# Optimization experiments

Measured on AMD Instinct MI355X. Metric: run time of the kernel, lower is better.

Reference implementation:

```python
import math
import jax
import jax.numpy as jnp
from jax import lax
import numpy as np

D_MODEL = 1024
BATCH = 8
SEQ = 8192
DEPTH = 2

HEAD_DIM = 64
MIX_HALF = D_MODEL // 2
GLA_HEADS = MIX_HALF // HEAD_DIM
FOX_HEADS = MIX_HALF // HEAD_DIM
GLA_RANK = 16
GLA_TAU = 16.0
GLA_CHUNK = 64
FOX_BLOCK = 128
S5_GROUP_WIDTH = 16
S5_GROUPS = MIX_HALF // S5_GROUP_WIDTH
S5_STATE = 64
S5_CHUNK = 128
SGU_GROUPS = 8
SGU_GROUP_WIDTH = MIX_HALF // SGU_GROUPS
SGU_CHUNK = 128
D_FF = 4 * D_MODEL
N_EVEN = (DEPTH + 1) // 2
N_ODD = DEPTH // 2
EPS = 1e-6
EVEN_SIZES = (MIX_HALF, MIX_HALF, MIX_HALF, MIX_HALF, GLA_RANK, MIX_HALF, MIX_HALF, MIX_HALF, FOX_HEADS)
EVEN_SPLITS = tuple(int(v) for v in np.cumsum(EVEN_SIZES)[:-1])
EVEN_WIDTH = int(sum(EVEN_SIZES))
ODD_WIDTH = 3 * MIX_HALF


def _rms(x):
    x = x.astype(jnp.float32)
    return x * lax.rsqrt(jnp.mean(x * x, axis=-1, keepdims=True) + EPS)


def _gla(q, k, v, log_a):
    B, S, H, Dh = q.shape
    n = S // GLA_CHUNK

    def chunks(t):
        return t.astype(jnp.float32).reshape(B, n, GLA_CHUNK, H, Dh).transpose(1, 0, 3, 2, 4)

    q = q.astype(jnp.float32) * (Dh ** -0.5)
    mask = jnp.tril(jnp.ones((GLA_CHUNK, GLA_CHUNK), dtype=bool))

    def step(state, inp):
        qc, kc, vc, lc = inp
        bc = jnp.cumsum(lc, axis=2)
        o_inter = jnp.einsum('bhtk,bhkv->bhtv', qc * jnp.exp(bc), state)
        diff = bc[:, :, :, None, :] - bc[:, :, None, :, :]
        decay = jnp.exp(jnp.where(mask[:, :, None], diff, -jnp.inf))
        scores = jnp.einsum('bhtk,bhtsk,bhsk->bhts', qc, decay, kc)
        o = o_inter + jnp.einsum('bhts,bhsv->bhtv', scores, vc)
        b_last = bc[:, :, -1:, :]
        state = (jnp.exp(b_last[:, :, 0, :])[..., None] * state
                 + jnp.einsum('bhsk,bhsv->bhkv', kc * jnp.exp(b_last - bc), vc))
        return state, o

    state0 = jnp.zeros((B, H, Dh, Dh), jnp.float32)
    _, o = lax.scan(step, state0, (chunks(q), chunks(k), chunks(v), chunks(log_a)))
    return o.transpose(1, 0, 3, 2, 4).reshape(B, S, H, Dh)


def _fox(q, k, v, f_logit, q_gain, k_gain):
    B, S, H, Dh = q.shape
    q = (_rms(q) * q_gain).transpose(0, 2, 1, 3)
    k = (_rms(k) * k_gain).transpose(0, 2, 1, 3)
    v = v.astype(jnp.float32).transpose(0, 2, 1, 3)
    cum = jnp.cumsum(jax.nn.log_sigmoid(f_logit.astype(jnp.float32)), axis=1).transpose(0, 2, 1)
    nb = S // FOX_BLOCK
    qb = q.reshape(B, H, nb, FOX_BLOCK, Dh).transpose(2, 0, 1, 3, 4)
    cb = cum.reshape(B, H, nb, FOX_BLOCK).transpose(2, 0, 1, 3)
    pos = jnp.arange(S, dtype=jnp.int32)
    pb = pos.reshape(nb, FOX_BLOCK)
    scale = Dh ** -0.5

    def block(args):
        qi, ci, pi = args
        logits = (jnp.einsum('bhqd,bhkd->bhqk', qi, k) * scale
                  + ci[..., None] - cum[:, :, None, :])
        logits = jnp.where(pi[:, None] >= pos[None, :], logits, -jnp.inf)
        return jnp.einsum('bhqk,bhkd->bhqd', jax.nn.softmax(logits, axis=-1), v)

    out = lax.map(block, (qb, cb, pb))
    return out.transpose(1, 0, 3, 2, 4).reshape(B, S, H, Dh)


def _ssm_combine(e1, e2):
    a1r, a1i, b1r, b1i = e1
    a2r, a2i, b2r, b2i = e2
    return (a2r * a1r - a2i * a1i,
            a2r * a1i + a2i * a1r,
            a2r * b1r - a2i * b1i + b2r,
            a2r * b1i + a2i * b1r + b2i)


def _s5(u, lam_re, lam_im, log_dt, b_re, b_im, c_re, c_im, d_skip):
    B, S, _ = u.shape
    f32 = jnp.float32
    lam_re, lam_im, b_re, b_im, c_re, c_im, d_skip = (
        t.astype(f32) for t in (lam_re, lam_im, b_re, b_im, c_re, c_im, d_skip))
    dt = jnp.exp(log_dt.astype(f32))[:, None]
    mag = jnp.exp(lam_re * dt)
    ang = lam_im * dt
    abar_re = mag * jnp.cos(ang)
    abar_im = mag * jnp.sin(ang)
    den = lam_re * lam_re + lam_im * lam_im
    coef_re = ((abar_re - 1.0) * lam_re + abar_im * lam_im) / den
    coef_im = (abar_im * lam_re - (abar_re - 1.0) * lam_im) / den
    bbar_re = coef_re[..., None] * b_re - coef_im[..., None] * b_im
    bbar_im = coef_re[..., None] * b_im + coef_im[..., None] * b_re
    n = S // S5_CHUNK
    uc = u.astype(f32).reshape(B, n, S5_CHUNK, S5_GROUPS, S5_GROUP_WIDTH).transpose(1, 0, 2, 3, 4)

    def step(carry, u_chunk):
        x_re0, x_im0 = carry
        bu_re = jnp.einsum('bcgi,gpi->bcgp', u_chunk, bbar_re)
        bu_im = jnp.einsum('bcgi,gpi->bcgp', u_chunk, bbar_im)
        a_re = jnp.broadcast_to(abar_re, bu_re.shape)
        a_im = jnp.broadcast_to(abar_im, bu_re.shape)
        acc_re, acc_im, x_re, x_im = lax.associative_scan(
            _ssm_combine, (a_re, a_im, bu_re, bu_im), axis=1)
        x_re = x_re + acc_re * x_re0[:, None] - acc_im * x_im0[:, None]
        x_im = x_im + acc_re * x_im0[:, None] + acc_im * x_re0[:, None]
        y = (jnp.einsum('bcgp,gip->bcgi', x_re, c_re)
             - jnp.einsum('bcgp,gip->bcgi', x_im, c_im)
             + d_skip * u_chunk)
        return (x_re[:, -1], x_im[:, -1]), y

    zeros = jnp.zeros((B, S5_GROUPS, S5_STATE), f32)
    _, y = lax.scan(step, (zeros, zeros), uc)
    return y.transpose(1, 0, 2, 3, 4).reshape(B, S, MIX_HALF)


def _sgu(z, ln_gain, ln_bias, w_s, b_s):
    B, S, _ = z.shape
    z = jax.nn.gelu(z.astype(jnp.float32))
    u, v = z[..., :MIX_HALF], z[..., MIX_HALF:]
    mu = jnp.mean(v, axis=-1, keepdims=True)
    var = jnp.mean(jnp.square(v - mu), axis=-1, keepdims=True)
    v = (v - mu) * lax.rsqrt(var + EPS) * ln_gain + ln_bias
    n = S // SGU_CHUNK
    v = v.reshape(B, n, SGU_CHUNK, SGU_GROUPS, SGU_GROUP_WIDTH)
    mask = jnp.tril(jnp.ones((SGU_CHUNK, SGU_CHUNK), dtype=bool))
    w = jnp.where(mask[None], w_s.astype(jnp.float32), 0.0)
    mixed = jnp.einsum('gts,bnsgc->bntgc', w, v) + b_s.astype(jnp.float32).T[None, None, :, :, None]
    return u * mixed.reshape(B, S, MIX_HALF)


def _even_mixer(h, w_in, w_out, w_lr, b_lr, gla_gain, b_f, q_gain, k_gain):
    B, S, _ = h.shape
    proj = jnp.einsum('bsd,de->bse', h, w_in)
    gq, gk, gv, gg, glr, fq, fk, fv, ff = jnp.split(proj, EVEN_SPLITS, axis=-1)

    def heads(t):
        return t.reshape(B, S, -1, HEAD_DIM)

    log_a = jax.nn.log_sigmoid((jnp.einsum('bsr,re->bse', glr, w_lr) + b_lr).astype(jnp.float32)) / GLA_TAU
    o_gla = _gla(heads(gq), heads(gk), heads(gv), heads(log_a))
    o_gla = _rms(o_gla) * gla_gain * jax.nn.silu(heads(gg).astype(jnp.float32))
    o_fox = _fox(heads(fq), heads(fk), heads(fv), ff + b_f, q_gain, k_gain)
    mixed = jnp.concatenate([o_gla.reshape(B, S, -1), o_fox.reshape(B, S, -1)], axis=-1)
    return jnp.einsum('bse,ed->bsd', mixed.astype(h.dtype), w_out)


def _odd_mixer(h, w_in, w_out, lam_re, lam_im, log_dt, b_re, b_im, c_re, c_im, d_skip,
               w_glu, b_glu, ln_gain, ln_bias, w_s, b_s):
    proj = jnp.einsum('bsd,de->bse', h, w_in)
    s5_in, sgu_z = proj[..., :MIX_HALF], proj[..., MIX_HALF:]
    y = jax.nn.gelu(_s5(s5_in, lam_re, lam_im, log_dt, b_re, b_im, c_re, c_im, d_skip))
    y = y * jax.nn.sigmoid(jnp.einsum('bse,ef->bsf', y, w_glu.astype(jnp.float32)) + b_glu)
    y_sgu = _sgu(sgu_z, ln_gain, ln_bias, w_s, b_s)
    mixed = jnp.concatenate([y, y_sgu], axis=-1)
    return jnp.einsum('bse,ed->bsd', mixed.astype(h.dtype), w_out)


def setup_inputs(seed: int = 0) -> dict:
    key = jax.random.key(seed)
    ks = jax.random.split(key, 30)
    f32 = jnp.float32

    def nrm(k, shape, scale):
        return jax.random.normal(k, shape, f32) * scale

    n_idx = jnp.arange(S5_STATE, dtype=f32)
    return {
        "x": nrm(ks[0], (BATCH, SEQ, D_MODEL), 1.0),
        "c": nrm(ks[1], (BATCH, D_MODEL), 1.0),
        "ada_w": nrm(ks[2], (DEPTH, D_MODEL, 6 * D_MODEL), D_MODEL ** -0.5),
        "ada_b": nrm(ks[3], (DEPTH, 6 * D_MODEL), 0.01),
        "even_w_in": nrm(ks[4], (N_EVEN, D_MODEL, EVEN_WIDTH), D_MODEL ** -0.5),
        "even_w_out": nrm(ks[5], (N_EVEN, D_MODEL, D_MODEL), D_MODEL ** -0.5),
        "gla_w_lr": nrm(ks[6], (N_EVEN, GLA_RANK, MIX_HALF), GLA_RANK ** -0.5),
        "gla_b_lr": nrm(ks[7], (N_EVEN, MIX_HALF), 0.01),
        "gla_gain": 1.0 + nrm(ks[8], (N_EVEN, GLA_HEADS, HEAD_DIM), 0.01),
        "fox_b_f": nrm(ks[9], (N_EVEN, FOX_HEADS), 0.01),
        "fox_q_gain": 1.0 + nrm(ks[10], (N_EVEN, FOX_HEADS, HEAD_DIM), 0.01),
        "fox_k_gain": 1.0 + nrm(ks[11], (N_EVEN, FOX_HEADS, HEAD_DIM), 0.01),
        "odd_w_in": nrm(ks[12], (N_ODD, D_MODEL, ODD_WIDTH), D_MODEL ** -0.5),
        "odd_w_out": nrm(ks[13], (N_ODD, D_MODEL, D_MODEL), D_MODEL ** -0.5),
        "s5_lam_re": -0.5 + nrm(ks[14], (N_ODD, S5_GROUPS, S5_STATE), 0.01),
        "s5_lam_im": jnp.pi * n_idx + nrm(ks[15], (N_ODD, S5_GROUPS, S5_STATE), 0.01),
        "s5_log_dt": jax.random.uniform(ks[16], (N_ODD, S5_GROUPS), f32,
                                        minval=math.log(1e-3), maxval=math.log(1e-1)),
        "s5_b_re": nrm(ks[17], (N_ODD, S5_GROUPS, S5_STATE, S5_GROUP_WIDTH), (2 * S5_GROUP_WIDTH) ** -0.5),
        "s5_b_im": nrm(ks[18], (N_ODD, S5_GROUPS, S5_STATE, S5_GROUP_WIDTH), (2 * S5_GROUP_WIDTH) ** -0.5),
        "s5_c_re": nrm(ks[19], (N_ODD, S5_GROUPS, S5_GROUP_WIDTH, S5_STATE), (2 * S5_STATE) ** -0.5),
        "s5_c_im": nrm(ks[20], (N_ODD, S5_GROUPS, S5_GROUP_WIDTH, S5_STATE), (2 * S5_STATE) ** -0.5),
        "s5_d": nrm(ks[21], (N_ODD, S5_GROUPS, S5_GROUP_WIDTH), 1.0),
        "s5_w_glu": nrm(ks[22], (N_ODD, MIX_HALF, MIX_HALF), MIX_HALF ** -0.5),
        "s5_b_glu": nrm(ks[23], (N_ODD, MIX_HALF), 0.01),
        "sgu_ln_gain": 1.0 + nrm(ks[24], (N_ODD, MIX_HALF), 0.01),
        "sgu_ln_bias": nrm(ks[25], (N_ODD, MIX_HALF), 0.01),
        "sgu_w_s": nrm(ks[26], (N_ODD, SGU_GROUPS, SGU_CHUNK, SGU_CHUNK), SGU_CHUNK ** -0.5),
        "sgu_b_s": 1.0 + nrm(ks[27], (N_ODD, SGU_GROUPS, SGU_CHUNK), 0.01),
        "mlp_w1": nrm(ks[28], (DEPTH, D_MODEL, D_FF), D_MODEL ** -0.5),
        "mlp_w2": nrm(ks[29], (DEPTH, D_FF, D_MODEL), D_FF ** -0.5),
    }


def reference(x, c, ada_w, ada_b, even_w_in, even_w_out, gla_w_lr, gla_b_lr, gla_gain,
              fox_b_f, fox_q_gain, fox_k_gain, odd_w_in, odd_w_out, s5_lam_re, s5_lam_im,
# ... rest of the reference not shown
```

## Files before the change

kernel.hip:

```cpp
#include <hip/hip_runtime.h>
#include <hip/hip_cooperative_groups.h>
#include <cstdio>
namespace cg = cooperative_groups;

#define LAS __attribute__((address_space(3)))
#define GAS __attribute__((address_space(1)))
typedef unsigned short bf16_t;
typedef short bf16x8 __attribute__((ext_vector_type(8)));
typedef short bf16x4 __attribute__((ext_vector_type(4)));
typedef float f32x4 __attribute__((ext_vector_type(4)));
typedef float f32x2 __attribute__((ext_vector_type(2)));
typedef unsigned u32x4 __attribute__((ext_vector_type(4)));
typedef unsigned u32x2 __attribute__((ext_vector_type(2)));

constexpr int T = 65536, SEQ = 8192, D = 1024, FFD = 4096;
constexpr int LD0 = 3840, LD1 = 1536;
constexpr int C_GQ = 0, C_GK = 512, C_GV = 1024, C_GG = 1536, C_FQ = 2048, C_FK = 2560, C_FV = 3072, C_LR = 3584, C_FF = 3600;
constexpr float EPS = 1e-6f;
constexpr size_t MiB = 1u << 20;
constexpr size_t WS_CTL = 0, WS_WIN0 = 2 * MiB, WS_WOUT0 = 10 * MiB, WS_W1_0 = 12 * MiB, WS_W2_0 = 20 * MiB, WS_WIN1 = 28 * MiB, WS_WOUT1 = 31 * MiB,
                 WS_WGLU = 33 * MiB, WS_W1_1 = 34 * MiB, WS_W2_1 = 42 * MiB, WS_WSB = 50 * MiB, WS_MOD = 51 * MiB, WS_S5P = 52 * MiB, WS_CUM = 53 * MiB,
                 WS_H = 64 * MiB, WS_MIX = 192 * MiB, WS_BIG = 320 * MiB, WS_WB0 = 832 * MiB, WS_WB1 = 896 * MiB, WS_WB2 = 920 * MiB, WS_END = 984 * MiB;
constexpr size_t WS_PRM = 56 * MiB, WS_ROWSS = 57 * MiB  , WS_SHW = 61 * MiB  , WS_YS5 = WS_BIG + 256 * MiB;
constexpr int PR_WLR = 0, PR_BLR = 8192, PR_GGAIN = 8704, PR_BF = 9216, PR_QG = 9280, PR_KG = 9792, PR_S5D = 10304, PR_BGLU = 10816, PR_LNG = 11328, PR_LNB = 11840, PR_BS = 12352;
// ... 159 lines not shown
#define PG8_LDA(dst, b, h) do { _Pragma("unroll") for (int m = 0; m < 4; ++m) _Pragma("unroll") for (int k = 0; k < 2; ++k) dst[m][k] = *(const LAS bf16x8*)(lds + PG8_SA(b, h) + aoff + m * 2048 + k * 1024); } while (0)
#define PG8_LDB(dst, b, h) do { _Pragma("unroll") for (int n = 0; n < 2; ++n) _Pragma("unroll") for (int k = 0; k < 2; ++k) dst[n][k] = *(const LAS bf16x8*)(lds + PG8_SB(b, h) + boff + n * 2048 + k * 1024); } while (0)
#define PG8_MMA(ai, bj, At, Bt) do { __builtin_amdgcn_s_setprio(1); _Pragma("unroll") for (int m = 0; m < 4; ++m) _Pragma("unroll") for (int n = 0; n < 2; ++n) _Pragma("unroll") for (int k = 0; k < 2; ++k) \
        acc[ai][bj][m][n] = __builtin_amdgcn_mfma_f32_16x16x32_bf16(Bt[n][k], At[m][k], acc[ai][bj][m][n], 0, 0, 0); __builtin_amdgcn_s_setprio(0); } while (0)
#define PG8_WAIT_V(n) asm volatile("s_waitcnt vmcnt(" #n ")" ::: "memory")
#define PG8_WAIT_L(n) asm volatile("s_waitcnt lgkmcnt(" #n ")" ::: "memory")
#define PG8_BAR __builtin_amdgcn_s_barrier()
#define PG8_SCHED __builtin_amdgcn_sched_barrier(0)
    Unit cur, nxt; int ui = 0;
    if (!S.next(0, cur)) return;
    f32x4 acc[2][2][4][2];
#pragma unroll
    for (int a = 0; a < 2; ++a)
#pragma unroll
        for (int b = 0; b < 2; ++b)
#pragma unroll
            for (int m = 0; m < 4; ++m)
#pragma unroll
                for (int n = 0; n < 2; ++n) acc[a][b][m][n] = (f32x4){0.f, 0.f, 0.f, 0.f};
    bf16x8 At[4][2], B0[2][2], B1[2][2];
    const char* cA = (const char*)g.A + (size_t)cur.pm * tstep; const char* cB = (const char*)g.Bt + (size_t)cur.pn * tstep + (size_t)(cur.pm >> 5) * g.bbatch;
    PG8_STAGE(PG8_SB(0, 0), cB, voffB); PG8_STAGE(PG8_SA(0, 0), cA, voffA); PG8_STAGE(PG8_SB(0, 1), cB + hstep, voffB); PG8_STAGE(PG8_SA(0, 1), cA + hstep, voffA);
    if (wr == 1) PG8_BAR;
    PG8_WAIT_V(4); PG8_BAR;
    PG8_STAGE(PG8_SB(1, 0), cB + kstep, voffB); PG8_STAGE(PG8_SA(1, 0), cA + kstep, voffA); PG8_STAGE(PG8_SB(1, 1), cB + hstep + kstep, voffB);
    PG8_WAIT_V(6); PG8_BAR;
    for (;;) {
        const bool has_next = S.next(ui + 1, nxt);
        const char* nA = has_next ? (const char*)g.A + (size_t)nxt.pm * tstep : cA; const char* nB = has_next ? (const char*)g.Bt + (size_t)nxt.pn * tstep + (size_t)(nxt.pm >> 5) * g.bbatch : cB;
        for (int t = 0; t < nt; t += 2) {
            const bool last = (t == nt - 2);
            const char* a1 = cA + (size_t)(t + 1) * kstep;
            const char* a2 = last ? nA : cA + (size_t)(t + 2) * kstep; const char* b2 = last ? nB : cB + (size_t)(t + 2) * kstep;
            const char* a3 = a2 + kstep; const char* b3 = b2 + kstep;
            PG8_LDB(B0, 0, 0); PG8_SCHED; PG8_LDA(At, 0, 0); PG8_STAGE(PG8_SA(1, 1), a1 + hstep, voffA);
            PG8_WAIT_L(8); PG8_BAR; PG8_WAIT_L(0); PG8_MMA(0, 0, At, B0); PG8_BAR; PG8_SCHED;
            PG8_LDB(B1, 0, 1); PG8_STAGE(PG8_SB(0, 0), b2, voffB);
            PG8_BAR; PG8_WAIT_L(0); PG8_MMA(0, 1, At, B1); PG8_BAR;
            PG8_LDA(At, 0, 1); PG8_STAGE(PG8_SA(0, 0), a2, voffA);
            PG8_BAR; PG8_WAIT_L(0); PG8_MMA(1, 0, At, B0); PG8_BAR; PG8_SCHED;
            PG8_STAGE(PG8_SB(0, 1), b2 + hstep, voffB);
            PG8_WAIT_V(6); PG8_BAR; PG8_MMA(1, 1, At, B1); PG8_BAR;
            PG8_LDB(B0, 1, 0); PG8_SCHED; PG8_LDA(At, 1, 0); PG8_STAGE(PG8_SA(0, 1), a2 + hstep, voffA);
            PG8_WAIT_L(8); PG8_BAR; PG8_WAIT_L(0); PG8_MMA(0, 0, At, B0); PG8_BAR; PG8_SCHED;
            PG8_LDB(B1, 1, 1); PG8_STAGE(PG8_SB(1, 0), b3, voffB);
            PG8_BAR; PG8_WAIT_L(0); PG8_MMA(0, 1, At, B1); PG8_BAR;
            PG8_LDA(At, 1, 1); PG8_STAGE(PG8_SA(1, 0), a3, voffA);
            PG8_BAR; PG8_WAIT_L(0); PG8_MMA(1, 0, At, B0); PG8_BAR; PG8_SCHED;
            PG8_STAGE(PG8_SB(1, 1), b3 + hstep, voffB);
            PG8_WAIT_V(6); PG8_BAR; PG8_MMA(1, 1, At, B1); PG8_BAR;
        }
        E(acc, cur, wr, wc, fr, fq);
        __builtin_amdgcn_s_waitcnt(0x0F70);
        if (!has_next) break;
#pragma unroll
        for (int a = 0; a < 2; ++a)
#pragma unroll
            for (int b = 0; b < 2; ++b)
#pragma unroll
                for (int m = 0; m < 4; ++m)
#pragma unroll
                    for (int n = 0; n < 2; ++n) acc[a][b][m][n] = (f32x4){0.f, 0.f, 0.f, 0.f};
        cur = nxt; cA = nA; cB = nB; ++ui;
    }
    PG8_WAIT_V(0);
    if (wr == 0) PG8_BAR;
    PG8_BAR;
#undef PG8_SA
#undef PG8_SB
#undef PG8_STAGE
#undef PG8_LDA
#undef PG8_LDB
#undef PG8_MMA
#undef PG8_WAIT_V
#undef PG8_WAIT_L
#undef PG8_BAR
#undef PG8_SCHED
}

}

__device__ __forceinline__ void tr_item(const float* W, int ldw, int ncol0, int K, int nblk, bf16_t* WT, int row_off, LAS float* scr, int item, int lane) {
    const int kb = item / nblk, nb = item % nblk, k0 = 64 * kb, n0 = 32 * nb;
#pragma unroll 8
    for (int i = 0; i < 32; ++i) { const int kk = 2 * i + (lane >> 5); scr[kk * 33 + (lane & 31)] = W[(size_t)(k0 + kk) * ldw + ncol0 + n0 + (lane & 31)]; }
    LDS_WAIT();
    const int c = lane & 7;
#pragma unroll
    for (int j = 0; j < 4; ++j) { const int n = (lane >> 3) + 8 * j; const LAS float* s = scr + (8 * c) * 33 + n;
        u32x4 o; o.x = pkbf(s[0 * 33], s[1 * 33]); o.y = pkbf(s[2 * 33], s[3 * 33]); o.z = pkbf(s[4 * 33], s[5 * 33]); o.w = pkbf(s[6 * 33], s[7 * 33]);
        *(u32x4*)(WT + (size_t)(row_off + n0 + n) * K + k0 + 8 * c) = o; }
    LDS_WAIT();
}

__device__ __forceinline__ void p0_prologue(const Args& a, LAS unsigned char* lds) {
    const int tid = otid(), lane = tid & 63, wave = __builtin_amdgcn_readfirstlane(tid >> 6);
    unsigned char* ws = a.ws;
    if (blockIdx.x < 192) {
        LAS float* cact = (LAS float*)lds;
        LAS float* red = (LAS float*)(lds + 32768);
        const float* c = a.in[1];
        for (int i = tid; i < 8192; i += NT) cact[i] = siluf_(c[i]);
        __syncthreads();
        const int item = blockIdx.x, layer = item / 96, e = 64 * (item % 96) + lane;
        const float* wp = a.in[2] + (size_t)layer * D * 6144 + e;
        float acc[8];
#pragma unroll
        for (int b = 0; b < 8; ++b) acc[b] = 0.f;
        for (int k0 = wave * 128; k0 < wave * 128 + 128; k0 += 8) {
            float wv[8];
#pragma unroll
            for (int i = 0; i < 8; ++i) wv[i] = wp[(size_t)(k0 + i) * 6144];
#pragma unroll
            for (int i = 0; i < 8; ++i)
#pragma unroll
                for (int b = 0; b < 8; ++b) acc[b] += cact[b * 1024 + k0 + i] * wv[i];
        }
#pragma unroll
        for (int b = 0; b < 8; ++b) red[(wave * 8 + b) * 64 + lane] = acc[b];
        __syncthreads();
        { const int b = tid >> 6; float s = 0.f;
#pragma unroll
          for (int w = 0; w < 8; ++w) s += red[(w * 8 + b) * 64 + lane];
          ((float*)(ws + WS_MOD))[(size_t)(layer * 8 + b) * 6144 + e] = s + a.in[3][layer * 6144 + e]; }
        __syncthreads();
    }
    {
        LAS float* scr = (LAS float*)(lds + wave * 16384);
        const int gw = blockIdx.x * 8 + wave, NGW = gridDim.x * 8;
        constexpr int I0 = 16 * 64, I1 = 16 * 48, I2 = 16 * 32, I3 = 16 * 128, I4 = 64 * 32, I5 = 16 * 48, I6 = 16 * 32, I7 = 8 * 16, I8 = I3, I9 = I4;
        constexpr int NIT = I0 + I1 + I2 + I3 + I4 + I5 + I6 + I7 + I8 + I9;
        for (int it = gw; it < NIT; it += NGW) {
            int r = it;
            if (r < I0) { tr_item(a.in[4], 3608, 0, 1024, 64, (bf16_t*)(ws + WS_WIN0), 0, scr, r, lane); continue; } r -= I0;
            if (r < I1) { tr_item(a.in[4], 3608, 2064, 1024, 48, (bf16_t*)(ws + WS_WIN0), 2048, scr, r, lane); continue; } r -= I1;
            if (r < I2) { tr_item(a.in[5], 1024, 0, 1024, 32, (bf16_t*)(ws + WS_WOUT0), 0, scr, r, lane); continue; } r -= I2;
            if (r < I3) { tr_item(a.in[28], 4096, 0, 1024, 128, (bf16_t*)(ws + WS_W1_0), 0, scr, r, lane); continue; } r -= I3;
            if (r < I4) { tr_item(a.in[29], 1024, 0, 4096, 32, (bf16_t*)(ws + WS_W2_0), 0, scr, r, lane); continue; } r -= I4;
            if (r < I5) { tr_item(a.in[12], 1536, 0, 1024, 48, (bf16_t*)(ws + WS_WIN1), 0, scr, r, lane); continue; } r -= I5;
            if (r < I6) { tr_item(a.in[13], 1024, 0, 1024, 32, (bf16_t*)(ws + WS_WOUT1), 0, scr, r, lane); continue; } r -= I6;
            if (r < I7) { tr_item(a.in[22], 512, 0, 512, 16, (bf16_t*)(ws + WS_WGLU), 0, scr, r, lane); continue; } r -= I7;
            if (r < I8) { tr_item(a.in[28] + (size_t)D * FFD, 4096, 0, 1024, 128, (bf16_t*)(ws + WS_W1_1), 0, scr, r, lane); continue; } r -= I8;
            tr_item(a.in[29] + (size_t)D * FFD, 1024, 0, 4096, 32, (bf16_t*)(ws + WS_W2_1), 0, scr, r, lane);
        }
    }
    {
        if (blockIdx.x == 0 && tid == 0) { unsigned* ctl = (unsigned*)(ws + WS_CTL); __hip_atomic_store(ctl, 0u, __ATOMIC_RELAXED, __HIP_MEMORY_SCOPE_AGENT); __hip_atomic_store(ctl + 64, 0u, __ATOMIC_RELAXED, __HIP_MEMORY_SCOPE_AGENT); }
        const int gt = blockIdx.x * NT + tid, NGT = gridDim.x * NT;
        bf16_t* win0 = (bf16_t*)(ws + WS_WIN0);
        for (int i = gt; i < 256 * 1024; i += NGT) { const int n = i >> 10, k = i & 1023; float v = 0.f;
            if (n < 16) v = a.in[4][(size_t)k * 3608 + 2048 + n]; else if (n < 24) v = a.in[4][(size_t)k * 3608 + 3600 + (n - 16)];
            win0[(size_t)(3584 + n) * 1024 + k] = (bf16_t)(pkbf(v, 0.f) & 0xffffu); }
        bf16_t* wsb = (bf16_t*)(ws + WS_WSB);
        for (int i = gt; i < 8 * 128 * 128; i += NGT) { const int t = (i >> 7) & 127, s = i & 127; const float v = (s <= t) ? a.in[26][i] : 0.f; wsb[i] = (bf16_t)(pkbf(v, 0.f) & 0xffffu); }
        { float* prm = (float*)(ws + WS_PRM);
          for (int i = gt; i < 8192; i += NGT) prm[PR_WLR + i] = a.in[6][i];
          for (int i = gt; i < 1024; i += NGT) prm[PR_BS + i] = a.in[27][i];
          for (int i = gt; i < 512; i += NGT) { prm[PR_BLR + i] = a.in[7][i]; prm[PR_GGAIN + i] = a.in[8][i]; prm[PR_QG + i] = a.in[10][i]; prm[PR_KG + i] = a.in[11][i]; prm[PR_S5D + i] = a.in[21][i];
              prm[PR_BGLU + i] = a.in[23][i]; prm[PR_LNG + i] = a.in[24][i]; prm[PR_LNB + i] = a.in[25][i]; }
          for (int i = gt; i < 8; i += NGT) prm[PR_BF + i] = a.in[9][i]; }
        float* abar = (float*)(ws + WS_S5P + S5_ABAR); bf16_t* Bb = (bf16_t*)(ws + WS_S5P + S5_BB); bf16_t* Cm = (bf16_t*)(ws + WS_S5P + S5_CM);
        for (int i = gt; i < 32 * 64; i += NGT) { const int g = i >> 6, p = i & 63;
            const float lr = a.in[14][i], li = a.in[15][i], dt = expf(a.in[16][g]);
            const float mag = expf(lr * dt), ang = li * dt, ar = mag * cosf(ang), ai = mag * sinf(ang), den = lr * lr + li * li;
            const float cr = ((ar - 1.0f) * lr + ai * li) / den, ci = (ai * lr - (ar - 1.0f) * li) / den;
            abar[2 * i] = ar; abar[2 * i + 1] = ai;
            for (int k = 0; k < 16; ++k) { const float br = a.in[17][(size_t)i * 16 + k], bi = a.in[18][(size_t)i * 16 + k];
                Bb[((size_t)g * 128 + p) * 16 + k] = (bf16_t)(pkbf(cr * br - ci * bi, 0.f) & 0xffffu);
                Bb[((size_t)g * 128 + 64 + p) * 16 + k] = (bf16_t)(pkbf(cr * bi + ci * br, 0.f) & 0xffffu); } }
        for (int i = gt; i < 32 * 16 * 64; i += NGT) { const int gi = i >> 6, p = i & 63;
            Cm[(size_t)gi * 128 + p] = (bf16_t)(pkbf(a.in[19][i], 0.f) & 0xffffu); Cm[(size_t)gi * 128 + 64 + p] = (bf16_t)(pkbf(-a.in[20][i], 0.f) & 0xffffu); }
    }
}

__device__ __forceinline__ void norm_phase(const float* x, const float* mod, int off_sh, int off_sc, bf16_t* H) {
    const int tid_ = otid(); const int lane = tid_ & 63, gw = blockIdx.x * 8 + (tid_ >> 6), NGW = gridDim.x * 8;
    for (int m = gw; m < T; m += NGW) {
        const GAS f32x4* xr = (const GAS f32x4*)(x + (size_t)m * D) + lane;
        const GAS float* mp = (const GAS float*)mod + (size_t)(m >> 13) * 6144;
        f32x4 v[4]; float s = 0.f;
#pragma unroll
        for (int j = 0; j < 4; ++j) { v[j] = xr[64 * j]; s += (v[j].x * v[j].x + v[j].y * v[j].y) + (v[j].z * v[j].z + v[j].w * v[j].w); }
#pragma unroll
        for (int o = 1; o < 64; o <<= 1) s += __shfl_xor(s, o);
        const float r = rsqrtf(s * (1.0f / D) + EPS);
        GAS u32x2* o8 = (GAS u32x2*)(H + (size_t)m * D) + lane;
#pragma unroll
        for (int j = 0; j < 4; ++j) { const f32x4 sc = *((const GAS f32x4*)(mp + off_sc) + lane + 64 * j), sh = *((const GAS f32x4*)(mp + off_sh) + lane + 64 * j);
            const f32x4 y = v[j] * r * (sc + 1.0f) + sh; u32x2 w; w.x = pkbf(y.x, y.y); w.y = pkbf(y.z, y.w); o8[64 * j] = w; }
    }
}

__device__ __forceinline__ void prep_item(unsigned char* ws, LAS unsigned char* lds, int item) {
    const int tid = otid(), lane = tid & 63, wave = tid >> 6;
    const GAS float* mod = (const GAS float*)(ws + WS_MOD);
    LAS float* sc = (LAS float*)lds; LAS float* sh = (LAS float*)(lds + 32768);
    const int site = item < 64 ? 0 : (item < 88 ? 1 : 2), rb = item < 64 ? item : (item < 88 ? item - 64 : item - 88);
// ... 302 lines not shown
    for (int pt = 0; pt < 8; ++pt) bfr[pt] = (q < 2) ? *(const GAS bf16x8*)(Bb + ((size_t)(g * 128 + 16 * pt + c)) * 16 + 8 * q) : zero8;
#pragma unroll
    for (int kk = 0; kk < 4; ++kk) cfr[kk] = *(const GAS bf16x8*)(Cm + (size_t)(g * 16 + c) * 128 + 32 * kk + 8 * q);
    float dsk[4];
#pragma unroll
    for (int j = 0; j < 4; ++j) dsk[j] = ((const GAS float*)(ws + WS_PRM))[PR_S5D + g * 16 + 4 * q + j];
    float xr = 0.f, xi = 0.f;
    for (int pass = 0; pass < 2; ++pass) {
        const size_t mbase = (size_t)b * SEQ + 1024 * w + c;
        bf16x8 uf_n = (q < 2) ? *(const GAS bf16x8*)(P1 + mbase * LD1 + 16 * g + 8 * q) : zero8;
        u32x2 uw_n = *(const GAS u32x2*)(P1 + mbase * LD1 + 16 * g + 4 * q);
        for (int sc = 0; sc < 64; ++sc) {
            const size_t m = mbase + 16 * sc;
            const bf16x8 uf = uf_n; const u32x2 uw = uw_n;
            if (sc + 1 < 64) { const size_t mn = m + 16;
                uf_n = (q < 2) ? *(const GAS bf16x8*)(P1 + mn * LD1 + 16 * g + 8 * q) : zero8; uw_n = *(const GAS u32x2*)(P1 + mn * LD1 + 16 * g + 4 * q); }
#pragma unroll
            for (int pt = 0; pt < 8; ++pt) { f32x4 acc = (f32x4){0.f, 0.f, 0.f, 0.f}; acc = MFMA16(bfr[pt], uf, acc); *(LAS f32x4*)(bu + c * 132 + 16 * pt + 4 * q) = acc; }
            LDS_WAIT();
#pragma unroll
            for (int tt = 0; tt < 16; ++tt) { const float br = bu[tt * 132 + lane], bi = bu[tt * 132 + 64 + lane];
                const float nr = ar * xr - ai * xi + br, ni = ar * xi + ai * xr + bi; xr = nr; xi = ni;
                if (pass) { xs[tt * 136 + lane] = (bf16_t)(pkbf(xr, 0.f) & 0xffffu); xs[tt * 136 + 64 + lane] = (bf16_t)(pkbf(xi, 0.f) & 0xffffu); } }
            if (pass) {
                LDS_WAIT();
                f32x4 acc = (f32x4){0.f, 0.f, 0.f, 0.f};
#pragma unroll
                for (int kk = 0; kk < 4; ++kk) { const bf16x8 xf = *(const LAS bf16x8*)(xs + c * 136 + 32 * kk + 8 * q); acc = MFMA16(cfr[kk], xf, acc); }
                const float y0 = gelu_tanh(acc[0] + dsk[0] * bflo(uw.x)), y1 = gelu_tanh(acc[1] + dsk[1] * bfhi(uw.x)), y2 = gelu_tanh(acc[2] + dsk[2] * bflo(uw.y)), y3 = gelu_tanh(acc[3] + dsk[3] * bfhi(uw.y));
                u32x2 ow; ow.x = pkbf(y0, y1); ow.y = pkbf(y2, y3);
                *(GAS u32x2*)(YS + m * 512 + 16 * g + 4 * q) = ow;
            }
            LDS_WAIT();
        }
        if (pass == 0) {
            E[w * 128 + lane] = xr; E[w * 128 + 64 + lane] = xi;
            __syncthreads();
            float cr = 0.f, ci = 0.f;
            for (int w2 = 0; w2 < w; ++w2) { const float er = E[w2 * 128 + lane], ei = E[w2 * 128 + 64 + lane]; const float nr = pr * cr - pi * ci + er, ni = pr * ci + pi * cr + ei; cr = nr; ci = ni; }
            xr = cr; xi = ci;
        }
    }
}

__device__ __forceinline__ void sgu_item(unsigned char* ws, LAS unsigned char* lds, int b, int n) {
    const int tid = otid(), lane = tid & 63, w = __builtin_amdgcn_readfirstlane(tid >> 6), c = lane & 15, q = lane >> 4;
    const GAS bf16_t* P1 = (const GAS bf16_t*)(ws + WS_BIG); GAS bf16_t* MIX = (GAS bf16_t*)(ws + WS_MIX); const GAS bf16_t* wsb = (const GAS bf16_t*)(ws + WS_WSB);
    LAS bf16_t* Vt = (LAS bf16_t*)lds;
    const size_t m0 = (size_t)b * SEQ + 128 * n;
    {
        const int s = tid >> 2, qq = tid & 3; const GAS bf16_t* vp = P1 + (m0 + s) * LD1 + 1024 + 128 * qq;
        u32x4 rv[16]; float sum = 0.f, ssq = 0.f;
#pragma unroll
        for (int i = 0; i < 16; ++i) { rv[i] = *(const GAS u32x4*)(vp + 8 * i); float f[8]; unpack8(rv[i], f);
#pragma unroll
            for (int e = 0; e < 8; ++e) { sum += f[e]; ssq += f[e] * f[e]; } }
        sum += __shfl_xor(sum, 1); sum += __shfl_xor(sum, 2); ssq += __shfl_xor(ssq, 1); ssq += __shfl_xor(ssq, 2);
        const float mu = sum * (1.0f / 512.0f), var = fmaxf(ssq * (1.0f / 512.0f) - mu * mu, 0.f), rstd = rsqrtf(var + EPS);
        const GAS float* lg = (const GAS float*)(ws + WS_PRM) + PR_LNG + 128 * qq; const GAS float* lb = (const GAS float*)(ws + WS_PRM) + PR_LNB + 128 * qq;
#pragma unroll
        for (int i = 0; i < 16; ++i) { float f[8]; unpack8(rv[i], f);
            const f32x4 g0 = *(const GAS f32x4*)(lg + 8 * i), g1 = *(const GAS f32x4*)(lg + 8 * i + 4), b0 = *(const GAS f32x4*)(lb + 8 * i), b1 = *(const GAS f32x4*)(lb + 8 * i + 4);
#pragma unroll
            for (int e = 0; e < 8; ++e) { const float gg = e < 4 ? g0[e & 3] : g1[e & 3], bb = e < 4 ? b0[e & 3] : b1[e & 3]; const float y = (f[e] - mu) * rstd * gg + bb;
                Vt[(128 * qq + 8 * i + e) * 136 + s] = (bf16_t)(pkbf(y, 0.f) & 0xffffu); } }
    }
    __syncthreads();
    const int nk = (w >> 1) + 1; const int trow = 16 * w + c; const size_t m = m0 + trow;
    for (int g = 0; g < 8; ++g) {
        f32x4 acc[4];
#pragma unroll
        for (int ct = 0; ct < 4; ++ct) acc[ct] = (f32x4){0.f, 0.f, 0.f, 0.f};
        for (int kk = 0; kk < nk; ++kk) { const bf16x8 wf = *(const GAS bf16x8*)(wsb + ((size_t)g * 128 + trow) * 128 + 32 * kk + 8 * q);
#pragma unroll
            for (int ct = 0; ct < 4; ++ct) { const bf16x8 vf = *(const LAS bf16x8*)(Vt + (64 * g + 16 * ct + c) * 136 + 32 * kk + 8 * q); acc[ct] = MFMA16(vf, wf, acc[ct]); } }
        const float bs = ((const GAS float*)(ws + WS_PRM))[PR_BS + g * 128 + trow];
#pragma unroll
        for (int ct = 0; ct < 4; ++ct) { const u32x2 uw = *(const GAS u32x2*)(P1 + m * LD1 + 512 + 64 * g + 16 * ct + 4 * q);
            u32x2 ow; ow.x = pkbf(bflo(uw.x) * (acc[ct][0] + bs), bfhi(uw.x) * (acc[ct][1] + bs)); ow.y = pkbf(bflo(uw.y) * (acc[ct][2] + bs), bfhi(uw.y) * (acc[ct][3] + bs));
            *(GAS u32x2*)(MIX + m * D + 512 + 64 * g + 16 * ct + 4 * q) = ow; }
    }
}

__device__ __forceinline__ void grid_bar(unsigned* bar, unsigned k) {
    asm volatile("s_waitcnt vmcnt(0) lgkmcnt(0)" ::: "memory");
    __syncthreads();
    if (threadIdx.x == 0) {
        const unsigned target = (k + 1u) * gridDim.x;
        __builtin_amdgcn_fence(__ATOMIC_RELEASE, "agent"); asm volatile("s_waitcnt vmcnt(0)" ::: "memory");
        __hip_atomic_fetch_add(bar, 1u, __ATOMIC_RELAXED, __HIP_MEMORY_SCOPE_AGENT);
        while (__hip_atomic_load(bar, __ATOMIC_RELAXED, __HIP_MEMORY_SCOPE_AGENT) < target) __builtin_amdgcn_s_sleep(1);
        __builtin_amdgcn_fence(__ATOMIC_ACQUIRE, "agent"); asm volatile("s_waitcnt vmcnt(0)" ::: "memory");
    }
    __syncthreads();
}
#define GSYNC(k) grid_bar((unsigned*)(a.ws + WS_CTL) + 128, (unsigned)(k))
__global__ void __launch_bounds__(NT, 2) mega_fwd(Args a) {
    extern __shared__ __attribute__((aligned(16))) unsigned char lds_raw[];
    LAS unsigned char* lds = (LAS unsigned char*)lds_raw;
    cg::grid_group grid = cg::this_grid();
    LAS int* slot = (LAS int*)(lds + LDS_BYTES - 64);
    grid.sync();
#ifndef NO_P0
    p0_prologue(a, lds);
#endif
    GSYNC(0);
    unsigned char* const ws0 = a.ws; const float* const x00 = a.in[0]; float* const xout0 = a.out;
    unsigned kb = 1;
    for (int ph = 1; ph <= 16; ++ph) {
        if (ph == 6 || ph == 9 || ph == 14) continue;
        unsigned char* ws = ws0; const float* x0 = x00; float* xout = xout0;
        asm volatile("" : "+s"(ws), "+s"(x0), "+s"(xout));

        const float* mod = (const float*)(ws + WS_MOD);
        bf16_t* H = (bf16_t*)(ws + WS_H); bf16_t* MIX = (bf16_t*)(ws + WS_MIX); bf16_t* BIG = (bf16_t*)(ws + WS_BIG);
        unsigned* ctl = (unsigned*)(ws + WS_CTL);
        const int layer = ph >= 9;
        const GAS float* modl = (const GAS float*)mod + (size_t)layer * 8 * 6144;
        GAS float* rowss = (GAS float*)(ws + WS_ROWSS); const GAS float* shw = (const GAS float*)(ws + WS_SHW);
#ifndef REPEAT_PH
#define REPEAT_PH -1
#endif
        for (int rep = 0; rep < ((ph == REPEAT_PH) ? 2 : 1); ++rep) {
        pg8::Gemm g{nullptr, nullptr, T, 0, 0, 0}; pg8::Epi E{0, 0, nullptr, 0, nullptr, nullptr, nullptr, nullptr, nullptr, nullptr, nullptr, 0};
        switch (ph) {
        case 1: norm_phase(x0, mod, 0, 1024, H); break;
        case 3: cum_phase(ws, lds); break;
        case 4:
            for (;;) { const int it = q_next(ctl + 256 * rep, slot); if (it >= 64 + 1024 + 152) break;
                if (it < 64) gla_item(ws, lds, it >> 3, it & 7); else if (it < 64 + 1024) { const int f = it - 64; fox_item(ws, lds, f >> 7, (f >> 4) & 7, f & 15); }
                else prep_item(ws, lds, it - 64 - 1024); }
            break;
        case 11:
            for (;;) { const int it = q_next(ctl + 64 + 256 * rep, slot); if (it >= 256 + 512) break;
                if (it < 256) s5_item(ws, lds, it >> 5, it & 31); else { const int f = it - 256; sgu_item(ws, lds, f >> 6, f & 63); } }
            break;
        case 2: g.A = H; g.Bt = (const bf16_t*)(ws + WS_WIN0); g.N = LD0; g.K = D; E.mode = 0; E.O = (GAS bf16_t*)BIG; E.ldc = LD0; break;
        case 5: g.A = MIX; g.Bt = (const bf16_t*)(ws + WS_WOUT0); g.N = D; g.K = D; E.mode = 6; E.O = (GAS bf16_t*)H; E.base32 = (const GAS float*)x0; E.gate = modl + 2048; E.rowss = rowss; break;
        case 7: g.A = H; g.Bt = (const bf16_t*)(ws + WS_WB0); g.bbatch = (size_t)FFD * D * 2; g.N = FFD; g.K = D; E.mode = 5; E.sub = 1; E.O = (GAS bf16_t*)BIG; E.ldc = FFD; E.rowss = rowss; E.shw = shw; E.ldsh = FFD; break;
        case 8: g.A = BIG; g.Bt = (const bf16_t*)(ws + WS_W2_0); g.N = D; g.K = FFD; E.mode = 7; E.O = (GAS bf16_t*)H; E.gate = modl + 5120; E.rowss = rowss; break;
        case 10: g.A = H; g.Bt = (const bf16_t*)(ws + WS_WB1); g.bbatch = (size_t)LD1 * D * 2; g.N = LD1; g.K = D; E.mode = 5; E.sub = 2; E.O = (GAS bf16_t*)BIG; E.ldc = LD1; E.rowss = rowss; E.shw = shw + 8 * 4096; E.ldsh = LD1; break;
        case 12: g.A = (const bf16_t*)(ws + WS_YS5); g.Bt = (const bf16_t*)(ws + WS_WGLU); g.N = 512; g.K = 512; E.mode = 3; E.O = (GAS bf16_t*)MIX; E.Y = (const GAS bf16_t*)(ws + WS_YS5); E.bias = (const GAS float*)(ws + WS_PRM) + PR_BGLU; break;
        case 13: g.A = MIX; g.Bt = (const bf16_t*)(ws + WS_WOUT1); g.N = D; g.K = D; E.mode = 7; E.O = (GAS bf16_t*)H; E.gate = modl + 2048; E.rowss = rowss; break;
        case 15: g.A = H; g.Bt = (const bf16_t*)(ws + WS_WB2); g.bbatch = (size_t)FFD * D * 2; g.N = FFD; g.K = D; E.mode = 5; E.sub = 1; E.O = (GAS bf16_t*)BIG; E.ldc = FFD; E.rowss = rowss; E.shw = shw + 16 * 4096; E.ldsh = FFD; break;
        case 16: g.A = BIG; g.Bt = (const bf16_t*)(ws + WS_W2_1); g.N = D; g.K = FFD; E.mode = 8; E.O = (GAS bf16_t*)H; E.out32 = (GAS float*)xout; E.gate = modl + 5120; break;
        default: break;
        }
        if (g.K != 0) { pg8::StaticOrder S; S.init(T, g.N, gridDim.x, blockIdx.x); pg8::gemm_phase(lds, g, S, E); }
        }
        if (ph != 16) { GSYNC(kb); ++kb; }
    }
}

extern "C" void kernel_launch(void* const* d_in, const int* in_sizes, int n_in, void* d_out, int out_size, void* d_ws, size_t ws_size, hipStream_t stream) {
    static int grid = 0;
    if (grid == 0) {
        if (n_in != 30 || out_size != T * D || ws_size < WS_END) { fprintf(stderr, "kernel_launch: unexpected shapes (n_in %d out %d ws %zu)\n", n_in, out_size, ws_size); grid = -1; return; }
        int dev = 0, cus = 0, per_cu = 0;
        hipGetDevice(&dev); hipDeviceGetAttribute(&cus, hipDeviceAttributeMultiprocessorCount, dev);
        hipFuncSetAttribute((const void*)mega_fwd, hipFuncAttributeMaxDynamicSharedMemorySize, LDS_BYTES);
        hipOccupancyMaxActiveBlocksPerMultiprocessor(&per_cu, (const void*)mega_fwd, NT, LDS_BYTES);
        if (per_cu < 1) { fprintf(stderr, "kernel_launch: occupancy query says %d blocks/CU\n", per_cu); per_cu = 1; }
        grid = cus * 1;
        (void)hipGetLastError();
    }
    if (grid < 0) return;
    (void)hipMemsetAsync((char*)d_ws + WS_CTL, 0, 4096, stream);
    Args a{};
    for (int i = 0; i < 30; ++i) a.in[i] = (const float*)d_in[i];
    a.out = (float*)d_out; a.ws = (unsigned char*)d_ws;
    void* args[] = {&a};
    hipError_t e = hipLaunchCooperativeKernel((const void*)mega_fwd, dim3(grid), dim3(NT), args, LDS_BYTES, stream);
    if (e != hipSuccess) fprintf(stderr, "cooperative launch failed: %s (grid %d)\n", hipGetErrorString(e), grid);
}
```

Baseline: 4.633 ms.

## Replace flat grid barrier with hierarchical per-XCD barrier and batch prologue loads

Replaces the single-counter grid barrier with a two-level barrier. Blocks first sync on a per-XCD counter, then one leader per XCD syncs on a top-level counter, with spin timeouts. The aim is to cut cross-die atomic contention at each phase boundary. The prologue transpose and modulation GEMV also now issue more global loads before use, to raise memory-level parallelism at the cost of more registers. The barrier logic is more complex, and the timeout escape could break correctness if it ever fires.

```diff
diff --git a/kernel.hip b/kernel.hip
--- a/kernel.hip
+++ b/kernel.hip
@@ -265,8 +265,11 @@
 
 __device__ __forceinline__ void tr_item(const float* W, int ldw, int ncol0, int K, int nblk, bf16_t* WT, int row_off, LAS float* scr, int item, int lane) {
     const int kb = item / nblk, nb = item % nblk, k0 = 64 * kb, n0 = 32 * nb;
-#pragma unroll 8
-    for (int i = 0; i < 32; ++i) { const int kk = 2 * i + (lane >> 5); scr[kk * 33 + (lane & 31)] = W[(size_t)(k0 + kk) * ldw + ncol0 + n0 + (lane & 31)]; }
+    float tv[32];
+#pragma unroll
+    for (int i = 0; i < 32; ++i) tv[i] = W[(size_t)(k0 + 2 * i + (lane >> 5)) * ldw + ncol0 + n0 + (lane & 31)];
+#pragma unroll
+    for (int i = 0; i < 32; ++i) scr[(2 * i + (lane >> 5)) * 33 + (lane & 31)] = tv[i];
     LDS_WAIT();
     const int c = lane & 7;
 #pragma unroll
@@ -290,12 +293,12 @@
         float acc[8];
 #pragma unroll
         for (int b = 0; b < 8; ++b) acc[b] = 0.f;
-        for (int k0 = wave * 128; k0 < wave * 128 + 128; k0 += 8) {
-            float wv[8];
-#pragma unroll
-            for (int i = 0; i < 8; ++i) wv[i] = wp[(size_t)(k0 + i) * 6144];
-#pragma unroll
-            for (int i = 0; i < 8; ++i)
+        for (int k0 = wave * 128; k0 < wave * 128 + 128; k0 += 32) {
+            float wv[32];
+#pragma unroll
+            for (int i = 0; i < 32; ++i) wv[i] = wp[(size_t)(k0 + i) * 6144];
+#pragma unroll
+            for (int i = 0; i < 32; ++i)
 #pragma unroll
                 for (int b = 0; b < 8; ++b) acc[b] += cact[b * 1024 + k0 + i] * wv[i];
         }
@@ -764,24 +767,76 @@
     }
 }
 
-__device__ __forceinline__ void grid_bar(unsigned* bar, unsigned k) {
+#define XB_TMO      128
+#define XB_XCNT(j)  (256  + 64 * (j))
+#define XB_XSUB(j)  (1280 + 64 * (j))
+#define XB_XGEN(j)  (2304 + 64 * (j))
+#define XB_TOP      3328
+#define XB_TOPGEN   3392
+#define XCD_BAR_WORDS 3456
+#define XB_SPIN_CAP (1u << 22)
+__device__ __forceinline__ unsigned xb_ld(unsigned* p)              { return __hip_atomic_load(p, __ATOMIC_RELAXED, __HIP_MEMORY_SCOPE_AGENT); }
+__device__ __forceinline__ unsigned xb_add(unsigned* p, unsigned v) { return __hip_atomic_fetch_add(p, v, __ATOMIC_RELAXED, __HIP_MEMORY_SCOPE_AGENT); }
+__device__ __forceinline__ unsigned xb_xcc_id() { return (unsigned)__builtin_amdgcn_s_getreg((3 << 11) | 20) & 0xFu; }
+#define XB_SPIN(cond, bar) do { unsigned _sp = 0; while (cond) { __builtin_amdgcn_s_sleep(1); \
+    if ((++_sp & 255u) == 0u) { if (xb_ld(&(bar)[XB_TMO])) break; if (_sp > XB_SPIN_CAP) { atomicAdd(&(bar)[XB_TMO], 1u); break; } } } } while (0)
+struct XcdBarrier { unsigned* bar; unsigned x; volatile LAS unsigned* st; };
+__device__ __forceinline__ XcdBarrier xcd_barrier_post(unsigned* bar, volatile LAS unsigned* st) {
+    XcdBarrier b; b.bar = bar; b.x = xb_xcc_id(); b.st = st;
+    if (threadIdx.x == 0) (void)xb_add(&bar[XB_XCNT(b.x)], 1u);
+    return b;
+}
+__device__ __forceinline__ void xcd_barrier_complete(unsigned* bar, unsigned x, unsigned& nloc, unsigned& nx) {
+    const unsigned G = gridDim.x * gridDim.y * gridDim.z;
+    unsigned sum, cnt, mine, sp = 0u;
+    for (;;) {
+        sum = 0u; cnt = 0u; mine = 0u;
+#pragma unroll
+        for (unsigned j = 0; j < 16; ++j) { const unsigned c = xb_ld(&bar[XB_XCNT(j)]); sum += c; cnt += (c > 0u) ? 1u : 0u; mine = (j == x) ? c : mine; }
+        if (sum == G) break;
+        __builtin_amdgcn_s_sleep(1);
+        if ((++sp & 255u) == 0u) { if (xb_ld(&bar[XB_TMO])) break; if (sp > XB_SPIN_CAP) { atomicAdd(&bar[XB_TMO], 1u); break; } }
+    }
+    nloc = mine > 0u ? mine : 1u; nx = cnt > 0u ? cnt : 1u;
+}
+__device__ __forceinline__ void xcd_barrier(const XcdBarrier& b) {
     asm volatile("s_waitcnt vmcnt(0) lgkmcnt(0)" ::: "memory");
     __syncthreads();
     if (threadIdx.x == 0) {
-        const unsigned target = (k + 1u) * gridDim.x;
-        __builtin_amdgcn_fence(__ATOMIC_RELEASE, "agent"); asm volatile("s_waitcnt vmcnt(0)" ::: "memory");
-        __hip_atomic_fetch_add(bar, 1u, __ATOMIC_RELAXED, __HIP_MEMORY_SCOPE_AGENT);
-        while (__hip_atomic_load(bar, __ATOMIC_RELAXED, __HIP_MEMORY_SCOPE_AGENT) < target) __builtin_amdgcn_s_sleep(1);
-        __builtin_amdgcn_fence(__ATOMIC_ACQUIRE, "agent"); asm volatile("s_waitcnt vmcnt(0)" ::: "memory");
+        unsigned* bar = b.bar;
+        __builtin_amdgcn_s_waitcnt(0);
+        unsigned nloc = b.st[0], nx = b.st[1];
+        if (nloc == 0u) { xcd_barrier_complete(bar, b.x, nloc, nx); b.st[0] = nloc; b.st[1] = nx; }
+        const unsigned old = xb_add(&bar[XB_XSUB(b.x)], 1u);
+        const unsigned gen = old / nloc;
+        if (old + 1u == (gen + 1u) * nloc) {
+            __builtin_amdgcn_fence(__ATOMIC_RELEASE, "agent");
+            asm volatile("s_waitcnt vmcnt(0)" ::: "memory");
+            const unsigned og = xb_add(&bar[XB_TOP], 1u);
+            const unsigned tg = og / nx;
+            if (og + 1u == (tg + 1u) * nx) xb_add(&bar[XB_TOPGEN], 1u);
+            else XB_SPIN(xb_ld(&bar[XB_TOPGEN]) == tg, bar);
+            __builtin_amdgcn_fence(__ATOMIC_ACQUIRE, "agent");
+            xb_add(&bar[XB_XGEN(b.x)], 1u);
+            asm volatile("s_waitcnt vmcnt(0)" ::: "memory");
+        } else {
+            XB_SPIN(xb_ld(&bar[XB_XGEN(b.x)]) == gen, bar);
+            __builtin_amdgcn_fence(__ATOMIC_ACQUIRE, "agent");
+            asm volatile("s_waitcnt vmcnt(0)" ::: "memory");
+        }
     }
     __syncthreads();
 }
-#define GSYNC(k) grid_bar((unsigned*)(a.ws + WS_CTL) + 128, (unsigned)(k))
+#define GSYNC(k) xcd_barrier(xbar)
 __global__ void __launch_bounds__(NT, 2) mega_fwd(Args a) {
     extern __shared__ __attribute__((aligned(16))) unsigned char lds_raw[];
     LAS unsigned char* lds = (LAS unsigned char*)lds_raw;
     cg::grid_group grid = cg::this_grid();
     LAS int* slot = (LAS int*)(lds + LDS_BYTES - 64);
+    volatile LAS unsigned* xst = (volatile LAS unsigned*)(lds + LDS_BYTES - 32);
+    if (threadIdx.x < 2) xst[threadIdx.x] = 0u;
+    __syncthreads();
+    XcdBarrier xbar = xcd_barrier_post((unsigned*)(a.ws + WS_CTL) + 1024, xst);
     grid.sync();
 #ifndef NO_P0
     p0_prologue(a, lds);
@@ -847,7 +902,7 @@
         (void)hipGetLastError();
     }
     if (grid < 0) return;
-    (void)hipMemsetAsync((char*)d_ws + WS_CTL, 0, 4096, stream);
+    (void)hipMemsetAsync((char*)d_ws + WS_CTL, 0, 32768, stream);
     Args a{};
     for (int i = 0; i < 30; ++i) a.in[i] = (const float*)d_in[i];
     a.out = (float*)d_out; a.ws = (unsigned char*)d_ws;
```

After: 4.484 ms. 1.03x faster.
